# Kernel tuning notes

Measured on AMD Instinct MI355X. Metric: run time of the kernel, lower is better.

## Reference

```python
import jax, jax.numpy as jnp
from jax import lax

D_MODEL = 2048
BATCH = 16
SEQ = 2048
DEPTH = 2

GRID_W = 64
CTX_LEN = 256
N_MOD = 9
FFN_DIM = 5632
HEAD_DIM = 128
HALF_ROT = HEAD_DIM // 2
ATTN_HEADS = 8
ATTN_KV_HEADS = 2
ATTN_GROUP = ATTN_HEADS // ATTN_KV_HEADS
ATTN_WIDTH = ATTN_HEADS * HEAD_DIM
KV_WIDTH = ATTN_KV_HEADS * HEAD_DIM
RET_HEADS = 4
RET_DK = 128
RET_DV = 128
RET_WIDTH = RET_HEADS * RET_DK
FOURIER_GROUPS = 4
FOURIER_GROUP_DIM = 128
FOURIER_WIDTH = FOURIER_GROUPS * FOURIER_GROUP_DIM
IN_WIDTH = ATTN_WIDTH + 2 * KV_WIDTH + 4 * RET_WIDTH + FOURIER_WIDTH
IN_SPLITS = (
    ATTN_WIDTH,
    ATTN_WIDTH + KV_WIDTH,
    ATTN_WIDTH + 2 * KV_WIDTH,
    ATTN_WIDTH + 2 * KV_WIDTH + RET_WIDTH,
    ATTN_WIDTH + 2 * KV_WIDTH + 2 * RET_WIDTH,
    ATTN_WIDTH + 2 * KV_WIDTH + 3 * RET_WIDTH,
    ATTN_WIDTH + 2 * KV_WIDTH + 4 * RET_WIDTH,
)
Q_BLOCK = 128
RET_CHUNK = 128
ROPE_THETA = 10000.0
RET_DECAY_BASE = 5
EPS = 1e-6


def rmsnorm(x, gain=None):
    xf = x.astype(jnp.float32)
    y = xf * lax.rsqrt(jnp.mean(xf * xf, axis=-1, keepdims=True) + EPS)
    if gain is not None:
        y = y * gain.astype(jnp.float32)
    return y.astype(x.dtype)


def modulate(x, shift, scale):
    return x * (1 + scale) + shift


def adaln(c_act, w_ada, b_ada):
    m = (c_act @ w_ada + b_ada).reshape(c_act.shape[0], N_MOD, D_MODEL)
    return [m[:, i, None, :] for i in range(N_MOD)]


def swiglu(x, w_gate, w_up, w_down):
    return (jax.nn.silu(x @ w_gate) * (x @ w_up)) @ w_down


def axial_rope_angles(rows):
    n = rows * GRID_W
    t = jnp.arange(n)
    row = jnp.repeat(jnp.arange(rows), GRID_W).astype(jnp.float32)
    col = (t % GRID_W).astype(jnp.float32)
    inv = ROPE_THETA ** (-jnp.arange(0, HALF_ROT, 2, dtype=jnp.float32) / HALF_ROT)
    return row[:, None] * inv[None], col[:, None] * inv[None]


def _rotate(xh, ang):
    half = xh.shape[-1] // 2
    x1, x2 = xh[..., :half], xh[..., half:]
    cos = jnp.cos(ang)[None, :, None, :].astype(xh.dtype)
    sin = jnp.sin(ang)[None, :, None, :].astype(xh.dtype)
    return jnp.concatenate([x1 * cos - x2 * sin, x1 * sin + x2 * cos], axis=-1)


def apply_axial_rope(x, ang_row, ang_col):
    return jnp.concatenate([_rotate(x[..., :HALF_ROT], ang_row),
                            _rotate(x[..., HALF_ROT:], ang_col)], axis=-1)


def gqa_attend(q, k, v):
    B, L, H, hd = q.shape
    nblk = L // Q_BLOCK
    qb = q.reshape(B, nblk, Q_BLOCK, ATTN_KV_HEADS, ATTN_GROUP, hd).transpose(1, 0, 2, 3, 4, 5)
    scale = hd ** -0.5

    def block(qi):
        s = jnp.einsum('bqkgd,bskd->bkgqs', qi, k, preferred_element_type=jnp.float32) * scale
        p = jax.nn.softmax(s, axis=-1).astype(v.dtype)
        return jnp.einsum('bkgqs,bskd->bqkgd', p, v)

    o = lax.map(block, qb)
    return o.transpose(1, 0, 2, 3, 4, 5).reshape(B, L, H * hd)


def retention_chunkwise(q, k, v, log_gamma, state0):
    B, H, L, dk = q.shape
    dv = v.shape[-1]
    C = RET_CHUNK
    n = L // C
    idx = jnp.arange(C, dtype=jnp.float32)
    lg = log_gamma[:, None]
    rel = idx[:, None] - idx[None, :]
    decay_in = jnp.where(rel[None] >= 0, jnp.exp(lg[:, :, None] * jnp.maximum(rel, 0.0)[None]), 0.0)
    decay_q = jnp.exp(lg * (idx + 1.0))[None, :, :, None]
    decay_k = jnp.exp(lg * (C - 1.0 - idx))[None, :, :, None]
    decay_c = jnp.exp(log_gamma * C)[None, :, None, None]
    qs = jnp.moveaxis(q.reshape(B, H, n, C, dk), 2, 0)
    ks = jnp.moveaxis(k.reshape(B, H, n, C, dk), 2, 0)
    vs = jnp.moveaxis(v.reshape(B, H, n, C, dv), 2, 0)

    def step(state, qkv):
        qc, kc, vc = qkv
        inner = jnp.einsum('bhid,bhjd->bhij', qc, kc) * decay_in
        o = jnp.einsum('bhij,bhje->bhie', inner, vc) + jnp.einsum('bhid,bhde->bhie', qc, state) * decay_q
        state = state * decay_c + jnp.einsum('bhjd,bhje->bhde', kc * decay_k, vc)
        return state, o

    state, o = lax.scan(step, state0, (qs, ks, vs))
    return jnp.moveaxis(o, 0, 2).reshape(B, H, L, dv), state


def retention_final_state(k, v, log_gamma):
    L = k.shape[2]
    w = jnp.exp(log_gamma[:, None] * (L - 1.0 - jnp.arange(L, dtype=jnp.float32))[None])
    return jnp.einsum('bhsd,bhse,hs->bhde', k, v, w)


def _ret_heads(t):
    B, L, _ = t.shape
    return t.reshape(B, L, RET_HEADS, -1).transpose(0, 2, 1, 3).astype(jnp.float32)


def _ret_output(o, zg):
    B, H, L, dv = o.shape
    o = o * lax.rsqrt(jnp.mean(o * o, axis=-1, keepdims=True) + EPS)
    o = o.transpose(0, 2, 1, 3).reshape(B, L, H * dv).astype(zg.dtype)
    return jax.nn.silu(zg) * o


def retention_mixer(rq, rk, rv, rg, rqc, rkc, rvc, rgc, ret_decay, need_ctx):
    log_g = -jnp.exp(ret_decay.astype(jnp.float32))
    q, k, v = _ret_heads(rq), _ret_heads(rk) * RET_DK ** -0.5, _ret_heads(rv)
    qc, kc, vc = _ret_heads(rqc), _ret_heads(rkc) * RET_DK ** -0.5, _ret_heads(rvc)
    flip = lambda t: t[:, :, ::-1]
    if need_ctx:
        zeros = jnp.zeros((kc.shape[0], RET_HEADS, RET_DK, RET_DV), jnp.float32)
        oc_f, s_f = retention_chunkwise(qc, kc, vc, log_g[0], zeros)
        oc_b, s_b = retention_chunkwise(flip(qc), flip(kc), flip(vc), log_g[1], zeros)
        y_ctx = _ret_output(oc_f + flip(oc_b), rgc)
    else:
        s_f = retention_final_state(kc, vc, log_g[0])
        s_b = retention_final_state(flip(kc), flip(vc), log_g[1])
        y_ctx = None
    o_f, _ = retention_chunkwise(q, k, v, log_g[0], s_f)
    o_b, _ = retention_chunkwise(flip(q), flip(k), flip(v), log_g[1], s_b)
    return _ret_output(o_f + flip(o_b), rg), y_ctx


def fourier_mix(z):
    B, L, _ = z.shape
    zf = z.reshape(B, L, FOURIER_GROUPS, FOURIER_GROUP_DIM).astype(jnp.float32)
    y = jnp.fft.fftn(zf, axes=(1, 3), norm='ortho').real
    return y.reshape(B, L, FOURIER_WIDTH).astype(z.dtype)


def merge_branches(u, y_f, y_a, y_r, w_bf, w_ba, w_br, w_mg, b_mg, w_out):
    g_f, g_a, g_r = jnp.split(jax.nn.sigmoid(u @ w_mg + b_mg), 3, axis=-1)
    m = g_f * (y_f @ w_bf) + g_a * (y_a @ w_ba) + g_r * (y_r @ w_br)
    return m @ w_out


def token_mixer(u, uc, ang_row, ang_col, w_in, q_norm, k_norm, ret_decay,
                w_bf, w_ba, w_br, w_mg, b_mg, w_out, need_ctx):
    B, L, _ = u.shape
    Lc = uc.shape[1]
    aq, ak, av, rq, rk, rv, rg, fz = jnp.split(u @ w_in, IN_SPLITS, axis=-1)
    aqc, akc, avc, rqc, rkc, rvc, rgc, fzc = jnp.split(uc @ w_in, IN_SPLITS, axis=-1)
    q = apply_axial_rope(rmsnorm(aq.reshape(B, L, ATTN_HEADS, HEAD_DIM), q_norm), ang_row, ang_col)
    k = apply_axial_rope(rmsnorm(ak.reshape(B, L, ATTN_KV_HEADS, HEAD_DIM), k_norm), ang_row, ang_col)
    v = av.reshape(B, L, ATTN_KV_HEADS, HEAD_DIM)
    kc = rmsnorm(akc.reshape(B, Lc, ATTN_KV_HEADS, HEAD_DIM), k_norm)
    vc = avc.reshape(B, Lc, ATTN_KV_HEADS, HEAD_DIM)
    y_attn = gqa_attend(q, jnp.concatenate([kc, k], axis=1), jnp.concatenate([vc, v], axis=1))
    y_ret, y_ret_c = retention_mixer(rq, rk, rv, rg, rqc, rkc, rvc, rgc, ret_decay, need_ctx)
    y_four = fourier_mix(fz)
    out = merge_branches(u, y_four, y_attn, y_ret, w_bf, w_ba, w_br, w_mg, b_mg, w_out)
    if need_ctx:
        qc = rmsnorm(aqc.reshape(B, Lc, ATTN_HEADS, HEAD_DIM), q_norm)
        y_attn_c = gqa_attend(qc, kc, vc)
        out_c = merge_branches(uc, fourier_mix(fzc), y_attn_c, y_ret_c,
                               w_bf, w_ba, w_br, w_mg, b_mg, w_out)
    else:
        out_c = None
    return out, out_c


def setup_inputs(seed: int = 0) -> dict:
    key = jax.random.key(seed)
    ks = jax.random.split(key, 32)
    f32 = jnp.float32
    nrm = lambda k, shape, s: jax.random.normal(k, shape, f32) * s
    gain = lambda k, shape: 1.0 + 0.02 * jax.random.normal(k, shape, f32)
    L = DEPTH
    gam = 1.0 - 2.0 ** (-(RET_DECAY_BASE + jnp.arange(RET_HEADS, dtype=f32)))
    decay_base = jnp.log(-jnp.log(gam))
    return {
        'x': nrm(ks[0], (BATCH, SEQ, D_MODEL), 1.0),
        'c': nrm(ks[1], (BATCH, D_MODEL), 1.0),
        'ctx': nrm(ks[2], (BATCH, CTX_LEN, D_MODEL), 1.0),
        'c_ctx': nrm(ks[3], (D_MODEL,), 1.0),
        'w_ada': nrm(ks[4], (L, D_MODEL, N_MOD * D_MODEL), 0.5 * D_MODEL ** -0.5),
        'b_ada': nrm(ks[5], (L, N_MOD * D_MODEL), 0.01),
        'ffn1_norm': gain(ks[6], (L, D_MODEL)),
        'ffn1_w_gate': nrm(ks[7], (L, D_MODEL, FFN_DIM), D_MODEL ** -0.5),
        'ffn1_w_up': nrm(ks[8], (L, D_MODEL, FFN_DIM), D_MODEL ** -0.5),
        'ffn1_w_down': nrm(ks[9], (L, FFN_DIM, D_MODEL), FFN_DIM ** -0.5),
        'mix_norm': gain(ks[10], (L, D_MODEL)),
        'w_in': nrm(ks[11], (L, D_MODEL, IN_WIDTH), D_MODEL ** -0.5),
        'q_norm': gain(ks[12], (L, HEAD_DIM)),
        'k_norm': gain(ks[13], (L, HEAD_DIM)),
        'ret_decay': decay_base[None, None, :] + nrm(ks[14], (L, 2, RET_HEADS), 0.01),
        'w_branch_fourier': nrm(ks[15], (L, FOURIER_WIDTH, D_MODEL), FOURIER_WIDTH ** -0.5),
        'w_branch_attn': nrm(ks[16], (L, ATTN_WIDTH, D_MODEL), ATTN_WIDTH ** -0.5),
        'w_branch_ret': nrm(ks[17], (L, RET_WIDTH, D_MODEL), RET_WIDTH ** -0.5),
        'w_merge_gate': nrm(ks[18], (L, D_MODEL, 3 * D_MODEL), D_MODEL ** -0.5),
        'b_merge_gate': nrm(ks[19], (L, 3 * D_MODEL), 0.01),
        'w_out': nrm(ks[20], (L, D_MODEL, D_MODEL), D_MODEL ** -0.5),
        'ffn2_norm': gain(ks[21], (L, D_MODEL)),
        'ffn2_w_gate': nrm(ks[22], (L, D_MODEL, FFN_DIM), D_MODEL ** -0.5),
        'ffn2_w_up': nrm(ks[23], (L, D_MODEL, FFN_DIM), D_MODEL ** -0.5),
        'ffn2_w_down': nrm(ks[24], (L, FFN_DIM, D_MODEL), FFN_DIM ** -0.5),
        'final_norm': gain(ks[25], (D_MODEL,)),
    }


def reference(x, c, ctx, c_ctx, w_ada, b_ada, ffn1_norm, ffn1_w_gate, ffn1_w_up, ffn1_w_down,
              mix_norm, w_in, q_norm, k_norm, ret_decay, w_branch_fourier, w_branch_attn,
              w_branch_ret, w_merge_gate, b_merge_gate, w_out, ffn2_norm, ffn2_w_gate,
              ffn2_w_up, ffn2_w_down, final_norm):
    n_lat = x.shape[1]
    rows = n_lat // GRID_W
    ang_row, ang_col = axial_rope_angles(rows)
    c_act = jax.nn.silu(c)
    cc_act = jax.nn.silu(c_ctx)[None]
    h, hc = x, ctx
    for l in range(DEPTH):
        need_ctx = l < DEPTH - 1
        m = adaln(c_act, w_ada[l], b_ada[l])
        mc = adaln(cc_act, w_ada[l], b_ada[l])
# ... rest of the reference not shown
```

## Files before the change

kernel.hip:

```cpp
#include <hip/hip_runtime.h>
#include <hip/hip_bf16.h>
#include <cstdio>
#include <cstdint>
#ifndef MK_PER_PHASE
#define MK_PER_PHASE 0
#endif
namespace pg8 {
#define PG8_LAS __attribute__((address_space(3)))
typedef unsigned short bf16_t;
typedef short bf16x8 __attribute__((ext_vector_type(8)));
typedef float f32x4 __attribute__((ext_vector_type(4)));
typedef unsigned u32x4 __attribute__((ext_vector_type(4)));
constexpr int BM = 256, BK = 64, HALF = 128, HTB = HALF * BK * 2  , STAGE_BYTES = 8 * HTB, NXCD = 8, WGM = 8;

__host__ __device__ __forceinline__ int lds_byte(int r, int c) { const int st = (r >> 4) * 2 + (c >> 5), rr = r & 15, cc = c & 31, ob = rr * 64 + cc * 2; return st * 1024 + (ob ^ (((ob >> 9) & 1) << 5)); }
__host__ __device__ __forceinline__ void stage_rc(int b, int& R, int& C) { const int st = b / 1024, sb = b % 1024, swz = sb ^ (((sb >> 9) & 1) << 5); R = (st >> 1) * 16 + swz / 64; C = (st & 1) * 32 + (swz % 64) / 2; }
__host__ __device__ __forceinline__ int perm32(int rho) { const int n = rho >> 4, i = rho & 15; return 8 * (i >> 2) + 4 * n + (i & 3); }

struct Unit { int pm, pn; };
struct Gemm { const bf16_t* A; const bf16_t* Bt; int M, N, K; int lda = 0, ldb = 0; };
__device__ __forceinline__ unsigned cvt_pk_bf16(float lo, float hi) { unsigned r; asm volatile("v_cvt_pk_bf16_f32 %0, %1, %2" : "=v"(r) : "v"(lo), "v"(hi)); return r; }
typedef float f32x2 __attribute__((ext_vector_type(2)));
struct Order2 {
    int nM1, nN1, nM2, nN2, pm2, split, a0, a1, n1, total, G, c;
// ... 571 lines not shown
  const int vb0 = (int)(uintptr_t)V_lds + v_rd_base(lane);
  struct { bf16x8 vs0, vs1, ks0, ks1; } sr_[SDEPTH];
#define SLOAD(i, k0) do { sr_[i].vs0 = ld8(&Vh[(long)((k0) + sr) * LDK + sc]); sr_[i].vs1 = ld8(&Vh[(long)((k0) + 32 + sr) * LDK + sc]); \
    sr_[i].ks0 = ld8(&Kh[(long)((k0) + sr) * LDK + sc]); sr_[i].ks1 = ld8(&Kh[(long)((k0) + 32 + sr) * LDK + sc]); } while (0)
#define SWRITE(b, i) do { *(bf16x8*)((char*)V_lds + (b) * SHM_V + vst0) = sr_[i].vs0;          \
    *(bf16x8*)((char*)V_lds + (b) * SHM_V + vst1) = sr_[i].vs1; int kc = sc * 2;               \
    *(bf16x8*)((char*)K_lds + (b) * SHM_K + KSWZ(sr, kc)) = sr_[i].ks0;                       \
    *(bf16x8*)((char*)K_lds + (b) * SHM_K + KSWZ(32 + sr, kc)) = sr_[i].ks1; } while (0)
#define SWAIT() do { asm volatile("s_waitcnt vmcnt(4)" ::: "memory"); } while (0)
#define RESC(a) do { if (__any((a) < 1.f)) { if (hi == 0) al_l[r32] = (a); asm volatile("s_waitcnt lgkmcnt(0)" ::: "memory"); \
    for (int d = 0; d < 4; ++d) for (int r = 0; r < 16; ++r) o[d][r] *= al_l[crow(r, hi)]; } } while (0)
  f32x16 pA0, pA1, pB0, pB1; float mnA, mnB, alA, alB; bf16x8 pa0, pa1, pa2, pa3; const int NT = seq / KVBLK;
  constexpr int SE = 0, SO = SDEPTH - 1;
  SLOAD(SE, 0); asm volatile("s_waitcnt vmcnt(0)" ::: "memory"); SWRITE(0, SE); __syncthreads();
  qkt(pA0, pA1, K_lds, qr, r32, hi); partialSM(pA0, pA1, m_reg, mnA, alA);
  SLOAD(SO, KVBLK); if (2 < NT) SLOAD(SE, 2 * KVBLK);
  SWAIT(); SWRITE(1, SO); __syncthreads();
  for (int j = 1; j + 1 < NT; j += 2) {
    SBAR(); qkt(pB0, pB1, (bf16*)((char*)K_lds + SHM_K), qr, r32, hi);
    finishSM(pA0, pA1, alA, l_reg, pa0, pa1, pa2, pa3); SBAR();
    SLOAD(SO, (j + SDEPTH) * KVBLK); SBAR();
    pv_d0(o, vb0, pa0, pa1, pa2, pa3); partialSM(pB0, pB1, m_reg, mnB, alB);
    __syncthreads(); SWAIT(); SWRITE(0, SE);
    RESC(alB); __syncthreads();
    SBAR(); qkt(pA0, pA1, K_lds, qr, r32, hi);
    finishSM(pB0, pB1, alB, l_reg, pa0, pa1, pa2, pa3); SBAR();
    if (j + 3 < NT) SLOAD(SE, (j + 1 + SDEPTH) * KVBLK); SBAR();
    pv_d0(o, vb0 + (int)SHM_V, pa0, pa1, pa2, pa3); partialSM(pA0, pA1, m_reg, mnA, alA);
    __syncthreads(); SWAIT(); SWRITE(1, SO);
    RESC(alA); __syncthreads();
  }
  SBAR(); qkt(pB0, pB1, (bf16*)((char*)K_lds + SHM_K), qr, r32, hi);
  finishSM(pA0, pA1, alA, l_reg, pa0, pa1, pa2, pa3); SBAR();
  pv_d0(o, vb0, pa0, pa1, pa2, pa3); partialSM(pB0, pB1, m_reg, mnB, alB);
  __syncthreads(); RESC(alB);
  finishSM(pB0, pB1, alB, l_reg, pa0, pa1, pa2, pa3); SBAR();
  pv_d0(o, vb0 + (int)SHM_V, pa0, pa1, pa2, pa3);
  if (hi == 0) li_l[r32] = l_reg; asm volatile("s_waitcnt lgkmcnt(0)" ::: "memory");
  float rli[16];
#pragma unroll
  for (int r = 0; r < 16; ++r) rli[r] = __builtin_amdgcn_rcpf(li_l[crow(r, hi)]);
  bf16* Ow = Ob + (long)(wid * QBLK) * LDO;
#pragma unroll
  for (int r = 0; r < 16; ++r) { int orow = crow(r, hi);
#pragma unroll
    for (int d0 = 0; d0 < 4; ++d0) Ow[(long)orow * LDO + d0 * 32 + r32] = f2bf(o[d0][r] * rli[r]); }
  __syncthreads();
#undef SLOAD
#undef SWRITE
#undef SWAIT
#undef RESC
}

__device__ __forceinline__ void ret_summary_unit(const bf16* __restrict__ Rb, unsigned short* KV, long rowbase, int h, float lgf, float lgb, char* lds) {
  int tid_ = threadIdx.x; asm volatile("" : "+v"(tid_)); const int tid = tid_, wid = tid >> 6, lane = tid & 63, r32 = lane & 31, hi = lane >> 5;
  const int dir = wid >> 2, db = wid & 3;
  char* Kim = lds; char* Vf = lds + 16384; char* Vb = lds + 32768;
  const int sr = tid >> 4, sc = (tid & 15) * 8, vst0 = v_st(sr, sc), vst1 = v_st(32 + sr, sc);
  const int vbK = (int)(uintptr_t)Kim + v_rd_base(lane) + db * 512;
  const int vbV = (int)(uintptr_t)(dir ? Vb : Vf) + v_rd_base(lane);
  f32x16 acc[4] = {};
  const bf16* Kp = Rb + rowbase * 2048 + 512 + h * 128 + sc; const bf16* Vp = Rb + rowbase * 2048 + 1024 + h * 128 + sc;
  bf16x8 nk0 = ld8(Kp + (long)sr * 2048), nk1 = ld8(Kp + (long)(sr + 32) * 2048), nv0 = ld8(Vp + (long)sr * 2048), nv1 = ld8(Vp + (long)(sr + 32) * 2048);
  for (int tile = 0; tile < 4; ++tile) {
    const int j0 = tile * 64 + sr, j1 = j0 + 32;
    const bf16x8 k0 = nk0, k1 = nk1, v0 = nv0, v1 = nv1;
    if (tile < 3) { nk0 = ld8(Kp + (long)(j0 + 64) * 2048); nk1 = ld8(Kp + (long)(j1 + 64) * 2048); nv0 = ld8(Vp + (long)(j0 + 64) * 2048); nv1 = ld8(Vp + (long)(j1 + 64) * 2048); }
    const float wf0 = __builtin_amdgcn_exp2f(lgf * (float)(255 - j0)), wf1 = __builtin_amdgcn_exp2f(lgf * (float)(255 - j1));
    const float wb0 = __builtin_amdgcn_exp2f(lgb * (float)j0), wb1 = __builtin_amdgcn_exp2f(lgb * (float)j1);
    u32x4 f0, f1, b0, b1;
#pragma unroll
    for (int q = 0; q < 4; ++q) { const float x0 = bf2f((unsigned short)v0[2 * q]), x1 = bf2f((unsigned short)v0[2 * q + 1]), y0 = bf2f((unsigned short)v1[2 * q]), y1 = bf2f((unsigned short)v1[2 * q + 1]);
      f0[q] = cvtpk(x0 * wf0, x1 * wf0); b0[q] = cvtpk(x0 * wb0, x1 * wb0); f1[q] = cvtpk(y0 * wf1, y1 * wf1); b1[q] = cvtpk(y0 * wb1, y1 * wb1); }
    *(bf16x8*)(Kim + vst0) = k0; *(bf16x8*)(Kim + vst1) = k1;
    *(u32x4*)(Vf + vst0) = f0; *(u32x4*)(Vf + vst1) = f1; *(u32x4*)(Vb + vst0) = b0; *(u32x4*)(Vb + vst1) = b1;
    __syncthreads();
#define RS_STEP(KS) do { const s16x4 al = tr_read<v_rd_off(0, KS, 0)>(vbK), ah = tr_read<v_rd_off(0, KS, 1)>(vbK); \
      const s16x4 l0 = tr_read<v_rd_off(0, KS, 0)>(vbV), h0 = tr_read<v_rd_off(0, KS, 1)>(vbV), l1 = tr_read<v_rd_off(1, KS, 0)>(vbV), h1 = tr_read<v_rd_off(1, KS, 1)>(vbV); \
      const s16x4 l2 = tr_read<v_rd_off(2, KS, 0)>(vbV), h2 = tr_read<v_rd_off(2, KS, 1)>(vbV), l3 = tr_read<v_rd_off(3, KS, 0)>(vbV), h3 = tr_read<v_rd_off(3, KS, 1)>(vbV); \
      asm volatile("s_waitcnt lgkmcnt(0)" ::: "memory"); SBAR(); const bf16x8 af = PKLH(al, ah); \
      acc[0] = __builtin_amdgcn_mfma_f32_32x32x16_bf16(af, PKLH(l0, h0), acc[0], 0, 0, 0); acc[1] = __builtin_amdgcn_mfma_f32_32x32x16_bf16(af, PKLH(l1, h1), acc[1], 0, 0, 0); \
      acc[2] = __builtin_amdgcn_mfma_f32_32x32x16_bf16(af, PKLH(l2, h2), acc[2], 0, 0, 0); acc[3] = __builtin_amdgcn_mfma_f32_32x32x16_bf16(af, PKLH(l3, h3), acc[3], 0, 0, 0); } while (0)
    RS_STEP(0); RS_STEP(1); RS_STEP(2); RS_STEP(3);
#undef RS_STEP
    __syncthreads();
  }
  unsigned short* out = KV + (size_t)dir * 16384;
#pragma unroll
  for (int eb = 0; eb < 4; ++eb)
#pragma unroll
    for (int g = 0; g < 4; ++g) { u32x2 w = {pg8::pk_h2(acc[eb][4 * g], acc[eb][4 * g + 1]), pg8::pk_h2(acc[eb][4 * g + 2], acc[eb][4 * g + 3])};
      *(u32x2*)(out + (size_t)(32 * eb + r32) * 128 + 32 * db + 8 * g + 4 * hi) = w; }
}

template <int CTRL> __device__ __forceinline__ float dppf(float x) { return __builtin_bit_cast(float, __builtin_amdgcn_mov_dpp(__builtin_bit_cast(int, x), CTRL, 0xf, 0xf, true)); }
__device__ __forceinline__ float half32_sum(float x) {
  x += dppf<0xB1>(x); x += dppf<0x4E>(x); x += dppf<0x124>(x); x += dppf<0x128>(x);
  auto s = __builtin_amdgcn_permlane16_swap(__float_as_uint(x), __float_as_uint(x), false, false);
  return __uint_as_float(s[0]) + __uint_as_float(s[1]);
}
__device__ __forceinline__ void ret_output_unit(const bf16* __restrict__ Rb, const bf16* __restrict__ Sf, const bf16* __restrict__ Sb, bf16* Y, long rowbase, int h, float lgf, float lgb, char* lds) {
  int tid_ = threadIdx.x; asm volatile("" : "+v"(tid_)); const int tid = tid_, wid = tid >> 6, lane = tid & 63, r32 = lane & 31, hi = lane >> 5;
  bf16* V_lds = (bf16*)lds; bf16* K_lds = (bf16*)(lds + SHM_V);
  const int a = wid * QBLK + r32;
  f32x16 o[4] = {}; bf16x8 qr[8];
  const bf16* Qw = Rb + (rowbase + a) * 2048 + h * 128 + hi * 8;
#pragma unroll
  for (int d0 = 0; d0 < 8; ++d0) qr[d0] = ld8(Qw + d0 * 16);
  const int sr = tid >> 4, sc = (tid & 15) * 8, vst0 = v_st(sr, sc), vst1 = v_st(32 + sr, sc);
  const int vb0 = (int)(uintptr_t)V_lds + v_rd_base(lane);
  const bf16* Kp = Rb + rowbase * 2048 + 512 + h * 128 + sc; const bf16* Vp = Rb + rowbase * 2048 + 1024 + h * 128 + sc;
  bf16x8 nk0 = ld8(Kp + (long)sr * 2048), nk1 = ld8(Kp + (long)(sr + 32) * 2048), nv0 = ld8(Vp + (long)sr * 2048), nv1 = ld8(Vp + (long)(sr + 32) * 2048);
  if (Sf != nullptr) {
    char* S_lds = lds + 2 * SHM_V;
    { bf16x8 st_[2][4];
#pragma unroll
      for (int dir = 0; dir < 2; ++dir)
#pragma unroll
        for (int i = 0; i < 4; ++i) st_[dir][i] = ld8((dir ? Sb : Sf) + (size_t)(sr + 32 * i) * 128 + sc);
#pragma unroll
      for (int dir = 0; dir < 2; ++dir)
#pragma unroll
        for (int i = 0; i < 4; ++i) *(bf16x8*)(S_lds + dir * 32768 + KSWZ(sr + 32 * i, sc * 2)) = st_[dir][i]; }
    __syncthreads();
    const float sf = __builtin_amdgcn_exp2f(lgf * (float)(a + 1)), sb = __builtin_amdgcn_exp2f(lgb * (float)(256 - a));
#pragma unroll
    for (int dir = 0; dir < 2; ++dir) { const float sc_ = dir ? sb : sf; const char* St = S_lds + dir * 32768;
#pragma unroll
      for (int d0 = 0; d0 < 8; ++d0) { u32x4 w;
#pragma unroll
        for (int q = 0; q < 4; ++q) w[q] = cvtpk(bf2f((unsigned short)qr[d0][2 * q]) * sc_, bf2f((unsigned short)qr[d0][2 * q + 1]) * sc_);
        const bf16x8 qs = *reinterpret_cast<bf16x8*>(&w); const int cb = (d0 * 16 + hi * 8) * 2;
#pragma unroll
        for (int eb = 0; eb < 4; ++eb) o[eb] = __builtin_amdgcn_mfma_f32_32x32x16_bf16(qs, *reinterpret_cast<const bf16x8*>(St + KSWZ(32 * eb + r32, cb)), o[eb], 0, 0, 0); } }
  }
  for (int tile = 0; tile < 4; ++tile) {
    const long j0 = tile * 64 + sr, j1 = j0 + 32;
    const bf16x8 k0 = nk0, k1 = nk1, v0 = nv0, v1 = nv1;
    if (tile < 3) { nk0 = ld8(Kp + (j0 + 64) * 2048); nk1 = ld8(Kp + (j1 + 64) * 2048); nv0 = ld8(Vp + (j0 + 64) * 2048); nv1 = ld8(Vp + (j1 + 64) * 2048); }
    *(bf16x8*)((char*)V_lds + vst0) = v0; *(bf16x8*)((char*)V_lds + vst1) = v1;
    *(bf16x8*)((char*)K_lds + KSWZ(sr, sc * 2)) = k0; *(bf16x8*)((char*)K_lds + KSWZ(32 + sr, sc * 2)) = k1;
    __syncthreads();
    f32x16 p0, p1; qkt(p0, p1, K_lds, qr, r32, hi);
#pragma unroll
    for (int r = 0; r < 16; ++r) {
      const int ja = tile * 64 + crow(r, hi), jb = ja + 32; const float da = (float)(a - ja), db_ = (float)(a - jb);
      const float wa = (da >= 0.f ? __builtin_amdgcn_exp2f(lgf * da) : 0.f) + (da <= 0.f ? __builtin_amdgcn_exp2f(-lgb * da) : 0.f);
      const float wb = (db_ >= 0.f ? __builtin_amdgcn_exp2f(lgf * db_) : 0.f) + (db_ <= 0.f ? __builtin_amdgcn_exp2f(-lgb * db_) : 0.f);
      p0[r] *= wa * SCALE; p1[r] *= wb * SCALE; }
    bf16x8 pa0, pa1, pa2, pa3; PK4(p0, 0, pa0); PK4(p0, 8, pa1); PK4(p1, 0, pa2); PK4(p1, 8, pa3);
    pv_d0(o, vb0, pa0, pa1, pa2, pa3);
    __syncthreads();
  }
  const bf16* Gp = Rb + (rowbase + wid * QBLK) * 2048 + 1536 + h * 128; bf16* Yp = Y + (rowbase + wid * QBLK) * 512 + h * 128;
  unsigned short gq[16][4];
#pragma unroll
  for (int r = 0; r < 16; ++r)
#pragma unroll
    for (int eb = 0; eb < 4; ++eb) gq[r][eb] = Gp[(long)crow(r, hi) * 2048 + 32 * eb + r32];
#pragma unroll
  for (int r = 0; r < 16; ++r) {
    float ss = o[0][r] * o[0][r] + o[1][r] * o[1][r] + o[2][r] * o[2][r] + o[3][r] * o[3][r];
    ss = half32_sum(ss);
    const float rs = __builtin_amdgcn_rsqf(ss * (1.0f / 128.0f) + 1e-6f); const int row = crow(r, hi);
#pragma unroll
    for (int eb = 0; eb < 4; ++eb) { const float g = bf2f(gq[r][eb]);
      const float sg = g * __builtin_amdgcn_rcpf(1.0f + __builtin_amdgcn_exp2f(-1.4426950408889634f * g));
      Yp[(long)row * 512 + 32 * eb + r32] = f2bf(o[eb][r] * rs * sg); } }
}
#undef PK4
#undef PKLH
#undef KSWZ
#undef SBAR
}
constexpr int NWAVES = 8, NTHR = 512;
constexpr int DM = 2048, NB = 16, SEQ = 2048, CTXL = 256, FFN = 5632, NMOD = 9, NMODC = NMOD * DM;
constexpr int TLAT = NB * SEQ, TCTX = NB * CTXL, TALL = TLAT + TCTX;
constexpr int NCAT = 3584 + 6144;
constexpr int KVROWS = SEQ + CTXL;
constexpr size_t MiB = 1u << 20;
constexpr size_t W_GU1 = 0, W_D1 = W_GU1 + (size_t)2 * FFN * DM, W_CAT = W_D1 + (size_t)DM * FFN, W_FOLD = W_CAT + (size_t)NCAT * DM, W_BF = W_FOLD + (size_t)1024 * DM,
                 W_BA = W_BF + (size_t)DM * 512, W_BR = W_BA + (size_t)DM * 1024, W_OUT = W_BR + (size_t)DM * 512, W_GU2 = W_OUT + (size_t)DM * DM, W_D2 = W_GU2 + (size_t)2 * FFN * DM,
                 W_END = W_D2 + (size_t)DM * FFN;
constexpr size_t WS_CTL = 0, CTL_ZERO_BYTES = 1 * MiB;
constexpr size_t WS_MOD = 1 * MiB;
constexpr size_t WS_AMAT = 4 * MiB;
constexpr size_t WS_AMATC = WS_AMAT + 16 * MiB;
constexpr size_t WS_HCTX = 21 * MiB;
constexpr size_t WS_W = 53 * MiB;
constexpr size_t WS_XN = 246 * MiB;
constexpr size_t WS_R = 390 * MiB;
constexpr size_t R_H = 0;
constexpr size_t R_Q = 0;
constexpr size_t R_K = 72 * MiB, R_V = 90 * MiB;
constexpr size_t R_RB = 108 * MiB;
constexpr size_t R_PTL = 252 * MiB, R_PTC = 316 * MiB;
constexpr size_t R_G = 324 * MiB;
constexpr size_t R_YR = 756 * MiB, R_YF = 792 * MiB, R_END = 828 * MiB;
constexpr size_t R_MODP = 0;
constexpr size_t X_KV = 0, X_ST = 76 * MiB;
constexpr size_t WS_END = WS_R + R_END;
static_assert(W_END * 2 <= (WS_XN - WS_W) && WS_MOD + (size_t)2 * 17 * NMODC * 4 <= WS_AMAT && WS_AMATC + 256 * 512 * 2 <= WS_HCTX && WS_HCTX + (size_t)TCTX * DM * 4 <= WS_W, "ws map 1");
// ... 256 lines not shown
    for (int j = 0; j < 8; ++j) gv[j] = *(const f32x4*)(gain + F.lane * 4 + 256 * j);
    for (int r = gw; r < TLAT; r += NGW) { const bf16* p = h + (size_t)r * DM + F.lane * 4; v2u w[8]; f32x4 v[8]; float ss = 0.f;
#pragma unroll
        for (int j = 0; j < 8; ++j) w[j] = *(const v2u*)(p + 256 * j);
#pragma unroll
        for (int j = 0; j < 8; ++j) { v[j] = (f32x4){hlo(w[j].x), hhi(w[j].x), hlo(w[j].y), hhi(w[j].y)}; ss += (v[j].x * v[j].x + v[j].y * v[j].y) + (v[j].z * v[j].z + v[j].w * v[j].w); }
        const float rstd = 1.0f / sqrtf(wave_sum(ss, F.lane) * (1.0f / DM) + 1e-6f);
#pragma unroll
        for (int j = 0; j < 8; ++j) *(f32x4*)(out + (size_t)r * DM + F.lane * 4 + 256 * j) = v[j] * rstd * gv[j]; }
}
__device__ __forceinline__ void p_qkprep(const Frame& F, bf16* Q, bf16* K, const float* __restrict__ qn, const float* __restrict__ kn, int nq_tokens) {
    LAS float* ctab = (LAS float*)F.lds; LAS float* stab = ctab + 2048;
    __syncthreads();
    for (int i = F.tid; i < 2048; i += NTHR) { const int pos = i >> 5, fi = i & 31; const float inv = exp2f(-(float)fi * (13.287712379549449f / 32.0f)); float s, c; sincosf((float)pos * inv, &s, &c); ctab[i] = c; stab[i] = s; }
    __syncthreads();
    const int sub = F.lane & 7, hw = F.lane >> 3;
    const int nqh = nq_tokens * 8, nkh = NB * KVROWS * 2, ngrp = (nqh + nkh) / 8;
    f32x4 gq[4], gk[4];
#pragma unroll
    for (int m = 0; m < 4; ++m) { gq[m] = *(const f32x4*)(qn + sub * 4 + 32 * m); gk[m] = *(const f32x4*)(kn + sub * 4 + 32 * m); }
    const int g0 = F.vcu * NWAVES + F.wave, gstep = F.G * NWAVES;
    v2u wn[4];
    if (g0 < ngrp) { const int hr = g0 * 8 + hw; const bf16* pn_ = (hr < nqh) ? Q + (size_t)hr * 128 : K + (size_t)(hr - nqh) * 128;
#pragma unroll
        for (int m = 0; m < 4; ++m) wn[m] = *(const v2u*)(pn_ + sub * 4 + 32 * m); }
    for (int grp = g0; grp < ngrp; grp += gstep) {
        const int hr = grp * 8 + hw; const bool isq = hr < nqh; bf16* p; int pos;
        if (isq) { const int tok = hr >> 3; p = Q + (size_t)hr * 128; pos = (tok < TLAT) ? (tok & 2047) : -1; }
        else { const int kh = hr - nqh, kvrow = kh >> 1, j = kvrow % KVROWS; p = K + (size_t)kh * 128; pos = (j >= CTXL) ? (j - CTXL) : -1; }
        v2u wc[4];
#pragma unroll
        for (int m = 0; m < 4; ++m) wc[m] = wn[m];
        if (grp + gstep < ngrp) { const int hr2 = (grp + gstep) * 8 + hw; const bf16* pn_ = (hr2 < nqh) ? Q + (size_t)hr2 * 128 : K + (size_t)(hr2 - nqh) * 128;
#pragma unroll
            for (int m = 0; m < 4; ++m) wn[m] = *(const v2u*)(pn_ + sub * 4 + 32 * m); }
        f32x4 x[4]; float ss = 0.f;
#pragma unroll
        for (int m = 0; m < 4; ++m) { const v2u w = wc[m]; x[m] = (f32x4){bflo(w.x), bfhi(w.x), bflo(w.y), bfhi(w.y)}; ss += (x[m].x * x[m].x + x[m].y * x[m].y) + (x[m].z * x[m].z + x[m].w * x[m].w); }
        ss += shx(ss, F.lane, 1); ss += shx(ss, F.lane, 2); ss += shx(ss, F.lane, 4);
        const float rstd = 1.0f / sqrtf(ss * (1.0f / 128.0f) + 1e-6f);
#pragma unroll
        for (int m = 0; m < 4; ++m) x[m] = x[m] * rstd * (isq ? gq[m] : gk[m]);
        if (pos >= 0) { const int pr = pos >> 6, pc = pos & 63;
#pragma unroll
            for (int j = 0; j < 4; ++j) { const int fi = sub * 4 + j;
                const float c0 = ctab[pr * 32 + fi], s0 = stab[pr * 32 + fi], c1 = ctab[pc * 32 + fi], s1 = stab[pc * 32 + fi];
                const float a1 = x[0][j], a2 = x[1][j], b1 = x[2][j], b2 = x[3][j];
                x[0][j] = a1 * c0 - a2 * s0; x[1][j] = a1 * s0 + a2 * c0; x[2][j] = b1 * c1 - b2 * s1; x[3][j] = b1 * s1 + b2 * c1; } }
#pragma unroll
        for (int m = 0; m < 4; ++m) { v2u o; o.x = pk2(x[m].x, x[m].y); o.y = pk2(x[m].z, x[m].w); *(v2u*)(p + sub * 4 + 32 * m) = o; }
    }
    __syncthreads();
}
__device__ __forceinline__ void p_ret_scan(const Frame& F, const unsigned short* __restrict__ KV, bf16* ST, const float* __restrict__ rdec) {
    const int total4 = 64 * 2 * 4096;
    for (int i = F.vcu * NTHR + F.tid; i < total4; i += F.G * NTHR) {
        const int ed = (i & 4095) * 4, dir = (i >> 12) & 1, bh = i >> 13, h = bh & 3;
        const float lg = -expf(rdec[dir * 4 + h]) * 1.4426950408889634f, g256 = exp2f(256.0f * lg);
        const unsigned short* kv = KV + ((size_t)(bh * 9) * 2 + dir) * 16384 + ed; bf16* st = ST + ((size_t)(bh * 8) * 2 + dir) * 16384 + ed;
        f32x4 kvv[9]; v2u kw[9];
#pragma unroll
        for (int b = 0; b < 9; ++b) kw[b] = *(const v2u*)(kv + (size_t)b * 2 * 16384);
#pragma unroll
        for (int b = 0; b < 9; ++b) kvv[b] = (f32x4){hlo(kw[b].x), hhi(kw[b].x), hlo(kw[b].y), hhi(kw[b].y)};
        f32x4 sv = kvv[0];
#pragma unroll
        for (int q = 1; q <= 8; ++q) { const int b = dir ? 9 - q : q;
            const f32x4 o = sv * att::SCALE; v2u w; w.x = pk2(o.x, o.y); w.y = pk2(o.z, o.w); *(v2u*)(st + (size_t)(b - 1) * 2 * 16384) = w;
            const f32x4 kb = dir ? kvv[9 - q] : kvv[q]; sv = sv * g256 + kb; }
    }
}
constexpr int PH_PER_LAYER = 13, N_PHASES = 2 + 2 * PH_PER_LAYER + 1;
struct Args { const float* in[26]; float* out; unsigned char* ws; int ph_lo, ph_hi; };
#ifndef PROBE_MASK
#define PROBE_MASK 0u
#endif
#define NREP(k) ((int)((PROBE_MASK >> (k)) & 1u) + 1)
__global__ void __launch_bounds__(NTHR, 2) mk_fwd(Args args) {
    extern __shared__ __attribute__((aligned(16))) unsigned char lds[];
    Frame F; F.lds = (LAS unsigned char*)lds; F.ldsg = lds;
    F.tid = threadIdx.x; F.lane = F.tid & 63; F.wave = __builtin_amdgcn_readfirstlane(F.tid >> 6);
    F.G = gridDim.x; { const int bx = blockIdx.x; F.vcu = (F.G % 8 == 0) ? (bx % 8) * (F.G / 8) + bx / 8 : bx; }
    unsigned* ctl = (unsigned*)(args.ws + WS_CTL);
    volatile LAS unsigned* MISC = (volatile LAS unsigned*)(F.lds + MISC_OFF);
    for (int u = F.tid; u < (LDS_BYTES - RING_BYTES) / 4; u += NTHR) ((LAS unsigned*)(F.lds + RING_BYTES))[u] = 0u;
    __syncthreads();
    const int lo = args.ph_lo, hi = args.ph_hi;
    XcdBarrier bar; bar.bar = ctl + CW_BAR; bar.x = 0; bar.st = nullptr;
    if (!MK_PER_PHASE) bar = xcd_barrier_post(ctl + CW_BAR, MISC + 8);
    int ph = 0; const int bx = (int)blockIdx.x;
#if MK_PER_PHASE
#define PH_ON (ph >= lo && ph < hi)
#else
#define PH_ON true
#endif
#define PH_FRAME() Frame P = F; { int t_ = threadIdx.x; asm volatile("" : "+v"(t_)); P.tid = t_; P.lane = t_ & 63; P.wave = __builtin_amdgcn_readfirstlane(t_ >> 6); int v_ = F.vcu, g_ = F.G; asm volatile("" : "+s"(v_), "+s"(g_)); P.vcu = v_; P.G = g_; } (void)P; \
    int pbx = (int)blockIdx.x; asm volatile("" : "+s"(pbx)); (void)pbx; \
    int z_ = 0; asm volatile("" : "+s"(z_)); unsigned char* ws = args.ws + z_; unsigned char* R = ws + WS_R; (void)R
#define IN(i) (args.in[(i) + z_])
#define PH_FRAME_Q(Q, widx, nw) Frame Q = F; { int t2_ = threadIdx.x; asm volatile("" : "+v"(t2_)); Q.tid = t2_; Q.lane = t2_ & 63; Q.wave = __builtin_amdgcn_readfirstlane(t2_ >> 6); Q.vcu = (widx); Q.G = (nw); }
#if MK_PER_PHASE
#define PH_END() do { ++ph; asm volatile("" : "+s"(ph)); } while (0)
#else
#define PH_END() do { XcdBarrier b_ = bar; asm volatile("" : "+s"(b_.x)); __attribute__((address_space(1))) unsigned* bp_ = (__attribute__((address_space(1))) unsigned*)b_.bar; asm volatile("" : "+s"(bp_)); b_.bar = (unsigned*)bp_; xcd_barrier(b_); } while (0)
#endif
#define P_HLAT ((bf16*)(args.out + z_))
#define P_HCTX ((bf16*)(ws + WS_HCTX))
#define P_HFIN ((bf16*)(R + 500 * MiB))
#define P_MOD ((float*)(ws + WS_MOD))
#define P_MODL (P_MOD + (size_t)l * 17 * NMODC)
#define P_WB ((bf16*)(ws + WS_W))
#define P_XN ((bf16*)(ws + WS_XN))
#define P_HB ((bf16*)(R + R_H))
#define P_QB ((bf16*)(R + R_Q))
#define P_KB ((bf16*)(R + R_K))
#define P_VB ((bf16*)(R + R_V))
#define P_RB ((bf16*)(R + R_RB))
#define P_PTL ((bf16*)(R + R_PTL))
#define P_PTC ((bf16*)(R + R_PTC))
#define P_GB ((bf16*)(R + R_G))
#define P_YR ((bf16*)(R + R_YR))
#define P_YF ((bf16*)(R + R_YF))
#define P_MODP ((float*)(R + R_MODP))
#define P_NYQP ((float*)(R + R_PTL + 40 * MiB))
#define NORM_CNT(k) ((unsigned*)(ws + WS_CTL) + 16384 + (k) * 144 * 16)
#define P_XBUF ((float*)(ws + 244 * MiB))
#define XL_ ((__attribute__((address_space(3))) unsigned char*)(F.lds + MISC_OFF + 1024))
#define P_KVS ((unsigned short*)(ws + WS_XN + X_KV))
#define P_STS ((bf16*)(ws + WS_XN + X_ST))

    if (PH_ON) for (int rep_ = 0; rep_ < NREP(19); ++rep_) { PH_FRAME();
        p_adaln_partial(P, IN(1), IN(3), IN(4), P_MODP);
        __syncthreads();
        { WSrc S{IN(7), IN(8), IN(9), IN(11), IN(18), IN(15), IN(16), IN(17), IN(20), IN(22), IN(23), IN(24)}; p_convert(P, S, P_WB, 0x003u); }
    }
    PH_END();
    if (PH_ON) for (int rep_ = 0; rep_ < NREP(20); ++rep_) { PH_FRAME(); p_mod_finalize(P, IN(5), P_MODP, P_MOD); }
    PH_END();

    for (int l = 0; l < 2; ++l) {
        const bool l0 = (l == 0);
        const int nMall = l0 ? 144 : 128;
        if (PH_ON) { PH_FRAME();
            if (l0) p_norm<false>(P, IN(0), IN(2), IN(6) + l * DM, P_MODL, 0, 1, TALL, P_XN);
        }
        if (l0) PH_END();
        if (PH_ON) for (int rep_ = 0; rep_ < NREP(1); ++rep_) { PH_FRAME(); pg8::Gemm g{P_XN, P_WB + W_GU1, TALL, 2 * FFN, DM}; pg8::Order2 S; S.rect(144, 44, P.G, pbx); pg8::EpiSwiglu E{P_HB, FFN, rep_ + 1 < NREP(1)};
            pg8::gemm_phase<pg8::EpiSwiglu, pg8::Order2, true, true, true, true>(F.lds, g, S, E);
            if (l0 && pbx >= (6336 % P.G) && (6336 % P.G) > 0) {
                PH_FRAME_Q(Q, pbx - (6336 % P.G), P.G - (6336 % P.G));
                WSrc S2{IN(7), IN(8), IN(9), IN(11), IN(18), IN(15), IN(16), IN(17), IN(20), IN(22), IN(23), IN(24)}; p_convert(Q, S2, P_WB, 0x004u); } }
        PH_END();
        if (PH_ON) for (int rep_ = 0; rep_ < NREP(2); ++rep_) { PH_FRAME(); pg8::Gemm g{P_HB, P_WB + W_D1, TALL, DM, FFN}; pg8::Order2 S; S.rect(144, 8, P.G, pbx); const bool dry = rep_ + 1 < NREP(2);
            (void)dry;
            if (l0) { pg8::EpiResidNorm<true, false> E{IN(0), IN(2), P_HLAT, P_HCTX, P_MODL, 2, 0.5f, IN(10) + l * DM, P_MODL, 3, 4, P_XN, nullptr, P_XBUF, NORM_CNT(l * 3 + 0), XL_}; pg8::gemm_phase<pg8::EpiResidNorm<true, false>, pg8::Order2, true, true, true, true>(F.lds, g, S, E); }
            else { pg8::EpiResidNorm<false, false> E{P_HLAT, P_HCTX, P_HLAT, P_HCTX, P_MODL, 2, 0.5f, IN(10) + l * DM, P_MODL, 3, 4, P_XN, nullptr, P_XBUF, NORM_CNT(l * 3 + 0), XL_}; pg8::gemm_phase<pg8::EpiResidNorm<false, false>, pg8::Order2, true, true, true, true>(F.lds, g, S, E); }
            if (pbx >= (1152 % P.G) && (1152 % P.G) > 0) {
                PH_FRAME_Q(Q, pbx - (1152 % P.G), P.G - (1152 % P.G));
                if (l0) { WSrc S2{IN(7), IN(8), IN(9), IN(11), IN(18), IN(15), IN(16), IN(17), IN(20), IN(22), IN(23), IN(24)}; p_convert(Q, S2, P_WB, 0xFD8u); __syncthreads();
                    p_fold(Q, IN(11), P_WB + W_FOLD); p_wbf_fold(Q, IN(15), P_WB + W_BF); p_consts(Q, (bf16*)(ws + WS_AMAT), (bf16*)(ws + WS_AMATC)); }
                else { const size_t a = (size_t)DM * FFN; WSrc S2{nullptr, nullptr, nullptr, nullptr, nullptr, nullptr, nullptr, nullptr, nullptr, IN(22) + a, IN(23) + a, IN(24) + a}; p_convert(Q, S2, P_WB, 0xE00u); } } }
        PH_END();
        if (PH_ON) { PH_FRAME();
            for (int rep_ = 0; rep_ < NREP(4); ++rep_) { pg8::Gemm g{P_XN, P_WB + W_CAT, TALL, NCAT, DM}; pg8::Order2 S;
              S.init(128, 38, 16, l0 ? 38 : 6, 128, l0 ? 38 : 2, l0 ? 0 : 4, l0 ? 0 : 6, P.G, pbx);
              pg8::EpiMix E{P_QB, P_KB, P_VB, P_RB, P_GB, IN(19) + (size_t)l * 6144};
              pg8::gemm_phase<pg8::EpiMix, pg8::Order2, true, true, true, true>(F.lds, g, S, E); }
            for (int rep_ = 0; rep_ < NREP(5); ++rep_) { pg8::Gemm g{P_WB + W_FOLD, P_XN, 512, TALL, DM}; pg8::Order2 S; S.rect(2, nMall, P.G, (pbx + (P.G >> 1)) % P.G);     pg8::EpiFold E{P_PTL, P_PTC};
              pg8::gemm_phase<pg8::EpiFold, pg8::Order2, true, true, true, true>(F.lds, g, S, E); }
        }
        PH_END();
        if (PH_ON) { PH_FRAME();
            p_qkprep(P, P_QB, P_KB, IN(12) + l * 128, IN(13) + l * 128, 0);
            for (int rep_ = 0; rep_ < NREP(7); ++rep_) for (int n = P.vcu; n < 576; n += P.G) { const int bh = n / 9, blk = n % 9, b = bh >> 2, h = bh & 3;
                const float lgf = -expf(IN(14)[l * 8 + h]) * 1.4426950408889634f, lgb = -expf(IN(14)[l * 8 + 4 + h]) * 1.4426950408889634f;
                const long rowbase = blk ? (long)b * SEQ + (blk - 1) * 256 : (long)TLAT + b * CTXL;
                att::ret_summary_unit(P_RB, P_KVS + (size_t)(bh * 9 + blk) * 2 * 16384, rowbase, h, lgf, lgb, (char*)lds); }
            __syncthreads();
            for (int rep_ = 0; rep_ < NREP(8); ++rep_) {
              { pg8::Gemm g{(bf16*)(ws + WS_AMAT), P_PTL, SEQ, 4096, SEQ}; pg8::Order2 S; S.rect(8, 16, P.G, pbx); pg8::EpiDft E{P_YF, 1.0f / 512.0f, SEQ, 0};
                pg8::gemm_phase<pg8::EpiDft, pg8::Order2, true, true>(F.lds, g, S, E); }
              { pg8::Gemm g{(bf16*)(ws + WS_AMAT) + (size_t)SEQ * SEQ, P_PTL + (size_t)16 * 256 * SEQ, SEQ, 4096, SEQ}; pg8::Order2 S; S.rect(8, 16, P.G, (pbx + (P.G >> 1)) % P.G); pg8::EpiDft E{P_YF, 1.0f / 512.0f, SEQ, 1};
                pg8::gemm_phase<pg8::EpiDft, pg8::Order2, true, true>(F.lds, g, S, E); } }
            if (l0) {
              { pg8::Gemm g{(bf16*)(ws + WS_AMATC), P_PTC, CTXL, 4096, CTXL}; pg8::Order2 S; S.rect(1, 16, P.G, (pbx + (P.G >> 2)) % P.G); pg8::EpiDft E{P_YF + (size_t)TLAT * 512, 0.005524271728019903f, CTXL, 0};
                pg8::gemm_phase<pg8::EpiDft, pg8::Order2, true, true>(F.lds, g, S, E); }
              { pg8::Gemm g{(bf16*)(ws + WS_AMATC) + (size_t)CTXL * CTXL, P_PTC + (size_t)16 * 256 * CTXL, CTXL, 4096, CTXL}; pg8::Order2 S; S.rect(1, 16, P.G, (pbx + 3 * (P.G >> 2)) % P.G); pg8::EpiDft E{P_YF + (size_t)TLAT * 512, 0.005524271728019903f, CTXL, 1};
                pg8::gemm_phase<pg8::EpiDft, pg8::Order2, true, true>(F.lds, g, S, E); } }
        }
        PH_END();
        if (PH_ON) { PH_FRAME();
            for (int rep_ = 0; rep_ < NREP(9); ++rep_) p_ret_scan(P, P_KVS, P_STS, IN(14) + l * 8);
            __syncthreads();
#pragma unroll 1
            for (int ks = 0; ks < 8; ++ks) { pg8::Gemm g{(bf16*)(ws + WS_AMAT) + ks * 256, P_PTL + (size_t)2 * 16 * 256 * SEQ + ks * 256, SEQ, 256, 256, SEQ, SEQ}; pg8::Order2 S; S.rect(8, 1, P.G, (pbx + P.G - 8 * ks) % P.G);
              pg8::EpiNyqP E{P_NYQP + (size_t)ks * SEQ * 64};
              pg8::gemm_phase<pg8::EpiNyqP, pg8::Order2, true, true>(F.lds, g, S, E); }
            if (l0) { pg8::Gemm g{(bf16*)(ws + WS_AMATC), P_PTC + (size_t)2 * 16 * 256 * CTXL, CTXL, 256, CTXL}; pg8::Order2 S; S.rect(1, 1, P.G, (pbx + (P.G >> 2)) % P.G); pg8::EpiNyq E{P_YF + (size_t)TLAT * 512, 0.005524271728019903f, CTXL};
              pg8::gemm_phase<pg8::EpiNyq, pg8::Order2, true, true>(F.lds, g, S, E); }
        }
        PH_END();
        if (PH_ON) { PH_FRAME();
            for (int i = P.vcu * NTHR + P.tid; i < SEQ * 64; i += P.G * NTHR) { const int t = i >> 6, c = i & 63; float sum = 0.f;
#pragma unroll
// ... 87 lines not shown
```

Measured before the change: 13.44 ms.

## Store retention summaries in fp32, branch decay weights by tile, move weight conversion earlier

Retention chunk summaries (KV) are now written and read as fp32 instead of packed half precision, which doubles their storage and traffic but removes pack/unpack work and rounding. The retention output unit gets fast paths for tiles that lie entirely before or after the query block, computing one exp2 per element with no branchy select. The weight conversion slice that used to run in the tail of the first FFN GEMM is folded into the initial adaLN phase. These are several unrelated tweaks, and the fp32 KV change also changes numerics slightly.

Result: no change. 13.39 ms (-0.3%).

```diff
diff --git a/kernel.hip b/kernel.hip
--- a/kernel.hip
+++ b/kernel.hip
@@ -647,7 +647,7 @@
 #undef RESC
 }
 
-__device__ __forceinline__ void ret_summary_unit(const bf16* __restrict__ Rb, unsigned short* KV, long rowbase, int h, float lgf, float lgb, char* lds) {
+__device__ __forceinline__ void ret_summary_unit(const bf16* __restrict__ Rb, float* KV, long rowbase, int h, float lgf, float lgb, char* lds) {
   int tid_ = threadIdx.x; asm volatile("" : "+v"(tid_)); const int tid = tid_, wid = tid >> 6, lane = tid & 63, r32 = lane & 31, hi = lane >> 5;
   const int dir = wid >> 2, db = wid & 3;
   char* Kim = lds; char* Vf = lds + 16384; char* Vb = lds + 32768;
@@ -680,12 +680,12 @@
 #undef RS_STEP
     __syncthreads();
   }
-  unsigned short* out = KV + (size_t)dir * 16384;
+  float* out = KV + (size_t)dir * 16384;
 #pragma unroll
   for (int eb = 0; eb < 4; ++eb)
 #pragma unroll
-    for (int g = 0; g < 4; ++g) { u32x2 w = {pg8::pk_h2(acc[eb][4 * g], acc[eb][4 * g + 1]), pg8::pk_h2(acc[eb][4 * g + 2], acc[eb][4 * g + 3])};
-      *(u32x2*)(out + (size_t)(32 * eb + r32) * 128 + 32 * db + 8 * g + 4 * hi) = w; }
+    for (int g = 0; g < 4; ++g) { const f32x4 v = {acc[eb][4 * g], acc[eb][4 * g + 1], acc[eb][4 * g + 2], acc[eb][4 * g + 3]};
+      *(f32x4*)(out + (size_t)(32 * eb + r32) * 128 + 32 * db + 8 * g + 4 * hi) = v; }
 }
 
 template <int CTRL> __device__ __forceinline__ float dppf(float x) { return __builtin_bit_cast(float, __builtin_amdgcn_mov_dpp(__builtin_bit_cast(int, x), CTRL, 0xf, 0xf, true)); }
@@ -737,12 +737,23 @@
     *(bf16x8*)((char*)K_lds + KSWZ(sr, sc * 2)) = k0; *(bf16x8*)((char*)K_lds + KSWZ(32 + sr, sc * 2)) = k1;
     __syncthreads();
     f32x16 p0, p1; qkt(p0, p1, K_lds, qr, r32, hi);
+    const int q0 = __builtin_amdgcn_readfirstlane(wid) * QBLK, t0 = tile * 64;
+    if (t0 + 63 < q0) {
+#pragma unroll
+      for (int r = 0; r < 16; ++r) { const int ja = t0 + crow(r, hi); const float da = (float)(a - ja);
+        p0[r] *= __builtin_amdgcn_exp2f(lgf * da) * SCALE; p1[r] *= __builtin_amdgcn_exp2f(lgf * (da - 32.f)) * SCALE; }
+    } else if (t0 > q0 + 31) {
+#pragma unroll
+      for (int r = 0; r < 16; ++r) { const int ja = t0 + crow(r, hi); const float da = (float)(ja - a);
+        p0[r] *= __builtin_amdgcn_exp2f(lgb * da) * SCALE; p1[r] *= __builtin_amdgcn_exp2f(lgb * (da + 32.f)) * SCALE; }
+    } else {
 #pragma unroll
     for (int r = 0; r < 16; ++r) {
       const int ja = tile * 64 + crow(r, hi), jb = ja + 32; const float da = (float)(a - ja), db_ = (float)(a - jb);
       const float wa = (da >= 0.f ? __builtin_amdgcn_exp2f(lgf * da) : 0.f) + (da <= 0.f ? __builtin_amdgcn_exp2f(-lgb * da) : 0.f);
       const float wb = (db_ >= 0.f ? __builtin_amdgcn_exp2f(lgf * db_) : 0.f) + (db_ <= 0.f ? __builtin_amdgcn_exp2f(-lgb * db_) : 0.f);
       p0[r] *= wa * SCALE; p1[r] *= wb * SCALE; }
+    }
     bf16x8 pa0, pa1, pa2, pa3; PK4(p0, 0, pa0); PK4(p0, 8, pa1); PK4(p1, 0, pa2); PK4(p1, 8, pa3);
     pv_d0(o, vb0, pa0, pa1, pa2, pa3);
     __syncthreads();
@@ -1105,17 +1116,15 @@
     }
     __syncthreads();
 }
-__device__ __forceinline__ void p_ret_scan(const Frame& F, const unsigned short* __restrict__ KV, bf16* ST, const float* __restrict__ rdec) {
+__device__ __forceinline__ void p_ret_scan(const Frame& F, const float* __restrict__ KV, bf16* ST, const float* __restrict__ rdec) {
     const int total4 = 64 * 2 * 4096;
     for (int i = F.vcu * NTHR + F.tid; i < total4; i += F.G * NTHR) {
         const int ed = (i & 4095) * 4, dir = (i >> 12) & 1, bh = i >> 13, h = bh & 3;
         const float lg = -expf(rdec[dir * 4 + h]) * 1.4426950408889634f, g256 = exp2f(256.0f * lg);
-        const unsigned short* kv = KV + ((size_t)(bh * 9) * 2 + dir) * 16384 + ed; bf16* st = ST + ((size_t)(bh * 8) * 2 + dir) * 16384 + ed;
-        f32x4 kvv[9]; v2u kw[9];
-#pragma unroll
-        for (int b = 0; b < 9; ++b) kw[b] = *(const v2u*)(kv + (size_t)b * 2 * 16384);
-#pragma unroll
-        for (int b = 0; b < 9; ++b) kvv[b] = (f32x4){hlo(kw[b].x), hhi(kw[b].x), hlo(kw[b].y), hhi(kw[b].y)};
+        const float* kv = KV + ((size_t)(bh * 9) * 2 + dir) * 16384 + ed; bf16* st = ST + ((size_t)(bh * 8) * 2 + dir) * 16384 + ed;
+        f32x4 kvv[9];
+#pragma unroll
+        for (int b = 0; b < 9; ++b) kvv[b] = *(const f32x4*)(kv + (size_t)b * 2 * 16384);
         f32x4 sv = kvv[0];
 #pragma unroll
         for (int q = 1; q <= 8; ++q) { const int b = dir ? 9 - q : q;
@@ -1179,13 +1188,13 @@
 #define NORM_CNT(k) ((unsigned*)(ws + WS_CTL) + 16384 + (k) * 144 * 16)
 #define P_XBUF ((float*)(ws + 244 * MiB))
 #define XL_ ((__attribute__((address_space(3))) unsigned char*)(F.lds + MISC_OFF + 1024))
-#define P_KVS ((unsigned short*)(ws + WS_XN + X_KV))
+#define P_KVS ((float*)(ws + WS_XN + X_KV))
 #define P_STS ((bf16*)(ws + WS_XN + X_ST))
 
     if (PH_ON) for (int rep_ = 0; rep_ < NREP(19); ++rep_) { PH_FRAME();
         p_adaln_partial(P, IN(1), IN(3), IN(4), P_MODP);
         __syncthreads();
-        { WSrc S{IN(7), IN(8), IN(9), IN(11), IN(18), IN(15), IN(16), IN(17), IN(20), IN(22), IN(23), IN(24)}; p_convert(P, S, P_WB, 0x003u); }
+        { WSrc S{IN(7), IN(8), IN(9), IN(11), IN(18), IN(15), IN(16), IN(17), IN(20), IN(22), IN(23), IN(24)}; p_convert(P, S, P_WB, 0x007u); }
     }
     PH_END();
     if (PH_ON) for (int rep_ = 0; rep_ < NREP(20); ++rep_) { PH_FRAME(); p_mod_finalize(P, IN(5), P_MODP, P_MOD); }
@@ -1199,10 +1208,7 @@
         }
         if (l0) PH_END();
         if (PH_ON) for (int rep_ = 0; rep_ < NREP(1); ++rep_) { PH_FRAME(); pg8::Gemm g{P_XN, P_WB + W_GU1, TALL, 2 * FFN, DM}; pg8::Order2 S; S.rect(144, 44, P.G, pbx); pg8::EpiSwiglu E{P_HB, FFN, rep_ + 1 < NREP(1)};
-            pg8::gemm_phase<pg8::EpiSwiglu, pg8::Order2, true, true, true, true>(F.lds, g, S, E);
-            if (l0 && pbx >= (6336 % P.G) && (6336 % P.G) > 0) {
-                PH_FRAME_Q(Q, pbx - (6336 % P.G), P.G - (6336 % P.G));
-                WSrc S2{IN(7), IN(8), IN(9), IN(11), IN(18), IN(15), IN(16), IN(17), IN(20), IN(22), IN(23), IN(24)}; p_convert(Q, S2, P_WB, 0x004u); } }
+            pg8::gemm_phase<pg8::EpiSwiglu, pg8::Order2, true, true, true, true>(F.lds, g, S, E); }
         PH_END();
         if (PH_ON) for (int rep_ = 0; rep_ < NREP(2); ++rep_) { PH_FRAME(); pg8::Gemm g{P_HB, P_WB + W_D1, TALL, DM, FFN}; pg8::Order2 S; S.rect(144, 8, P.G, pbx); const bool dry = rep_ + 1 < NREP(2);
             (void)dry;
```
